# Optimization experiments

Hardware: AMD Instinct MI355X
Metric: run time of the kernel (lower is better)

## Reference

```python
import jax, jax.numpy as jnp
from jax import lax

D_MODEL = 1024
BATCH = 32
SEQ = 256
DEPTH = 4
DEC_BATCH = 4
DEC_SEQ = 4096
PAST_LEN = 256

GRID_W = 64
N_MIXERS = 3
D_INNER = D_MODEL
RMS_EPS = 1e-6
RWKV_HEAD = 64
RWKV_HEADS = D_INNER // RWKV_HEAD
DECAY_LORA = 64
ICL_LORA = 64
GN_EPS = 64e-5
HEAD_DIM = 64
N_HEADS = D_INNER // HEAD_DIM
KV_HEADS = 4
Q_PER_KV = N_HEADS // KV_HEADS
ROPE_FREQS = HEAD_DIM // 4
ROPE_BASE = 10000.0
Q_BLOCK = 128
ATTN_IN_COLS = (N_HEADS + 2 * KV_HEADS) * HEAD_DIM + D_INNER
CONV_W = 3
N_LAYERS_A = (DEPTH + 2) // 3
N_LAYERS_B = (DEPTH + 1) // 3
N_LAYERS_C = DEPTH // 3


def rmsnorm(x, w):
    x32 = x.astype(jnp.float32)
    y = x32 * lax.rsqrt(jnp.mean(x32 * x32, axis=-1, keepdims=True) + RMS_EPS)
    return (y * w.astype(jnp.float32)).astype(x.dtype)


def neighbours(x):
    z = jnp.zeros_like(x[:, :1])
    prev = jnp.concatenate([z, x[:, :-1]], axis=1)
    nxt = jnp.concatenate([x[:, 1:], z], axis=1)
    return prev, nxt


def axial_rope_tables(rows):
    row = jnp.repeat(jnp.arange(rows), GRID_W)
    col = jnp.tile(jnp.arange(GRID_W), rows)
    inv = ROPE_BASE ** (-jnp.arange(ROPE_FREQS, dtype=jnp.float32) / ROPE_FREQS)
    ang = jnp.stack([row, col], axis=-1).astype(jnp.float32)[:, :, None] * inv
    return jnp.cos(ang), jnp.sin(ang)


def rope2d(x, cos, sin):
    xa = x.astype(jnp.float32).reshape(x.shape[:-1] + (2, 2, ROPE_FREQS))
    x1, x2 = xa[..., 0, :], xa[..., 1, :]
    c, s = cos[:, None], sin[:, None]
    out = jnp.stack([x1 * c - x2 * s, x2 * c + x1 * s], axis=-2)
    return out.reshape(x.shape).astype(x.dtype)


def block_attention(q, k, v):
    b, s = q.shape[:2]
    nb = s // Q_BLOCK
    qb = q.reshape(b, nb, Q_BLOCK, KV_HEADS, Q_PER_KV, HEAD_DIM).swapaxes(0, 1)
    scale = HEAD_DIM ** -0.5

    def one_block(qi):
        sc = jnp.einsum('bqkgd,btkd->bkgqt', qi, k).astype(jnp.float32) * scale
        pr = jax.nn.softmax(sc, axis=-1).astype(v.dtype)
        return jnp.einsum('bkgqt,btkd->bqkgd', pr, v)

    o = lax.map(one_block, qb)
    return o.swapaxes(0, 1).reshape(b, s, N_HEADS * HEAD_DIM)


def bidir_delta_scan(r, w, k, v, kk, a, s0):
    def orient(t):
        return jnp.concatenate([t[:, :, :1], jnp.flip(t[:, :, 1:], axis=1)], axis=2)

    xs = tuple(jnp.moveaxis(orient(t), 1, 0) for t in (r, w, k, v, kk, a))

    def step(S, inp):
        r_t, w_t, k_t, v_t, kk_t, a_t = inp
        sa = jnp.einsum('bdhvk,bdhk->bdhv', S, -kk_t)
        S = (S * w_t[..., None, :] + sa[..., None] * (kk_t * a_t)[..., None, :]
             + v_t[..., None] * k_t[..., None, :])
        return S, jnp.einsum('bdhvk,bdhk->bdhv', S, r_t)

    s_final, ys = lax.scan(step, s0, xs)
    return orient(jnp.moveaxis(ys, 0, 1)), s_final


def rwkv_mixer(h, p, j, s0):
    b, s, _ = h.shape
    prev, nxt = neighbours(h)
    xx = 0.5 * (prev + nxt) - h
    xs = h[:, :, None, :] + xx[:, :, None, :] * p['rwkv_mu'][j]
    rkvg = jnp.einsum('bsmd,mde->bsme', xs[:, :, :4], p['rwkv_w_in'][j])
    r, k, v, g = rkvg[:, :, 0], rkvg[:, :, 1], rkvg[:, :, 2], rkvg[:, :, 3]
    xw, xa = xs[:, :, 4], xs[:, :, 5]
    lw = p['rwkv_decay0'][j] + jnp.einsum(
        'bszr,zre->bsze', jnp.tanh(jnp.einsum('bsd,zdr->bszr', xw, p['rwkv_decay1'][j])), p['rwkv_decay2'][j])
    decay = jnp.exp(-jnp.exp(-jax.nn.softplus(-lw.astype(jnp.float32)) - 0.5))
    icl = jax.nn.sigmoid((p['rwkv_icl0'][j] + jnp.einsum(
        'bszr,zre->bsze', jnp.einsum('bsd,zdr->bszr', xa, p['rwkv_icl1'][j]), p['rwkv_icl2'][j])).astype(jnp.float32))

    def heads(t):
        return t.reshape(t.shape[:-1] + (RWKV_HEADS, RWKV_HEAD)).astype(jnp.float32)

    kk = heads(k * p['rwkv_k_k'][j])
    kk = kk / jnp.maximum(jnp.sqrt(jnp.sum(kk * kk, axis=-1, keepdims=True)), 1e-12)
    k_dir = k[:, :, None].astype(jnp.float32) * (1.0 + (icl - 1.0) * p['rwkv_k_a'][j].astype(jnp.float32))
    r_h, v_h, k_h, w_h, a_h = heads(r), heads(v), heads(k_dir), heads(decay), heads(icl)

    def two(t):
        return jnp.broadcast_to(t[:, :, None], (b, s, 2) + t.shape[2:])

    y, s_final = bidir_delta_scan(two(r_h), w_h, k_h, two(v_h), two(kk), a_h, s0)
    y = y.sum(axis=2)
    mu = jnp.mean(y, axis=-1, keepdims=True)
    var = jnp.mean(jnp.square(y - mu), axis=-1, keepdims=True)
    y = ((y - mu) * lax.rsqrt(var + GN_EPS)).reshape(b, s, D_INNER)
    y = y * p['rwkv_gn_w'][j].astype(jnp.float32) + p['rwkv_gn_b'][j].astype(jnp.float32)
    bonus = (jnp.sum(r_h[:, :, None] * k_h * p['rwkv_r_k'][j].astype(jnp.float32), axis=-1, keepdims=True)
             * v_h[:, :, None]).sum(axis=2).reshape(b, s, D_INNER)
    out = ((y + bonus) * jax.nn.silu(g.astype(jnp.float32))).astype(h.dtype)
    return out @ p['rwkv_w_out'][j], s_final.astype(h.dtype)


def attn_qkvg(h, p, j):
    b, s, _ = h.shape
    nq, nk = N_HEADS * HEAD_DIM, KV_HEADS * HEAD_DIM
    proj = h @ p['attn_w_in'][j]
    q = rmsnorm(proj[..., :nq].reshape(b, s, N_HEADS, HEAD_DIM), p['attn_q_norm'][j])
    k = rmsnorm(proj[..., nq:nq + nk].reshape(b, s, KV_HEADS, HEAD_DIM), p['attn_k_norm'][j])
    v = proj[..., nq + nk:nq + 2 * nk].reshape(b, s, KV_HEADS, HEAD_DIM)
    g = proj[..., nq + 2 * nk:]
    return q, k, v, g


def attn_context(h, p, j):
    q, k, v, g = attn_qkvg(h, p, j)
    o = block_attention(q, k, v)
    return (o * jax.nn.silu(g)) @ p['attn_w_out'][j], (k, v)


def attn_latent(h, p, j, k_ctx, v_ctx, cos, sin):
    q, k, v, g = attn_qkvg(h, p, j)
    q, k = rope2d(q, cos, sin), rope2d(k, cos, sin)
    k_all = jnp.concatenate([k, k_ctx.astype(k.dtype)], axis=1)
    v_all = jnp.concatenate([v, v_ctx.astype(v.dtype)], axis=1)
    o = block_attention(q, k_all, v_all)
    return (o * jax.nn.silu(g)) @ p['attn_w_out'][j]


def conv_mixer(h, p, j):
    proj = h @ p['conv_w_in'][j]
    bg, cg, u, g = jnp.split(proj, 4, axis=-1)
    u = cg * u
    prev, nxt = neighbours(u)
    w = p['conv_w'][j]
    u = prev * w[0] + u * w[1] + nxt * w[2] + p['conv_b'][j]
    return (bg * u * jax.nn.silu(g)) @ p['conv_w_out'][j]


def sublayer(x, cond, p, i, mixer_fn):
    ada = jax.nn.silu(cond) @ p['w_ada'][i] + p['b_ada'][i]
    shift, scale, gate = jnp.split(ada[:, None, :], 3, axis=-1)
    h = rmsnorm(x, p['norm_pre'][i]) * (1.0 + scale) + shift
    m, extra = mixer_fn(h)
    return x + gate * rmsnorm(m, p['norm_post'][i]), extra


def setup_inputs(seed: int = 0) -> dict:
    key = jax.random.key(seed)
    ks = iter(jax.random.split(key, 64))
    D, E = D_MODEL, D_INNER

    def nrm(shape, scale):
        return jax.random.normal(next(ks), shape, jnp.float32) * scale

    def uni(shape):
        return jax.random.uniform(next(ks), shape, jnp.float32)

    return {
        'x_prompt': nrm((BATCH, SEQ, D), 1.0),
        'x_sample': nrm((DEC_BATCH, DEC_SEQ, D), 1.0),
        'state_rwkv': nrm((DEC_BATCH, N_LAYERS_A, 2, RWKV_HEADS, RWKV_HEAD, RWKV_HEAD), 0.3),
        'cache_k': nrm((DEC_BATCH, N_LAYERS_B, PAST_LEN, KV_HEADS, HEAD_DIM), 1.0),
        'cache_v': nrm((DEC_BATCH, N_LAYERS_B, PAST_LEN, KV_HEADS, HEAD_DIM), 1.0),
        'c': nrm((DEC_BATCH, D), 1.0),
        'c_ctx': nrm((D,), 1.0),
        'norm_pre': 1.0 + nrm((DEPTH, D), 0.02),
        'norm_post': 1.0 + nrm((DEPTH, D), 0.02),
        'w_ada': nrm((DEPTH, D, 3 * D), 0.5 * D ** -0.5),
        'b_ada': nrm((DEPTH, 3 * D), 0.02),
        'rwkv_mu': uni((N_LAYERS_A, 6, D)),
        'rwkv_w_in': nrm((N_LAYERS_A, 4, D, E), D ** -0.5),
        'rwkv_decay0': nrm((N_LAYERS_A, 2, E), 0.5),
        'rwkv_decay1': nrm((N_LAYERS_A, 2, D, DECAY_LORA), D ** -0.5),
        'rwkv_decay2': nrm((N_LAYERS_A, 2, DECAY_LORA, E), 0.3 * DECAY_LORA ** -0.5),
        'rwkv_icl0': nrm((N_LAYERS_A, 2, E), 0.5),
        'rwkv_icl1': nrm((N_LAYERS_A, 2, D, ICL_LORA), D ** -0.5),
        'rwkv_icl2': nrm((N_LAYERS_A, 2, ICL_LORA, E), 0.3 * ICL_LORA ** -0.5),
        'rwkv_k_k': 0.85 + nrm((N_LAYERS_A, E), 0.02),
        'rwkv_k_a': 1.0 + nrm((N_LAYERS_A, E), 0.02),
        'rwkv_r_k': nrm((N_LAYERS_A, RWKV_HEADS, RWKV_HEAD), 0.1),
        'rwkv_gn_w': 1.0 + nrm((N_LAYERS_A, E), 0.02),
        'rwkv_gn_b': nrm((N_LAYERS_A, E), 0.02),
        'rwkv_w_out': nrm((N_LAYERS_A, E, D), E ** -0.5),
        'attn_w_in': nrm((N_LAYERS_B, D, ATTN_IN_COLS), D ** -0.5),
        'attn_q_norm': 1.0 + nrm((N_LAYERS_B, HEAD_DIM), 0.02),
        'attn_k_norm': 1.0 + nrm((N_LAYERS_B, HEAD_DIM), 0.02),
        'attn_w_out': nrm((N_LAYERS_B, E, D), E ** -0.5),
        'conv_w_in': nrm((N_LAYERS_C, D, 4 * E), D ** -0.5),
        'conv_w': nrm((N_LAYERS_C, CONV_W, E), CONV_W ** -0.5),
        'conv_b': nrm((N_LAYERS_C, E), 0.02),
        'conv_w_out': nrm((N_LAYERS_C, E, D), E ** -0.5),
    }


def reference(x_prompt, x_sample, state_rwkv, cache_k, cache_v, c, c_ctx,
              norm_pre, norm_post, w_ada, b_ada,
              rwkv_mu, rwkv_w_in, rwkv_decay0, rwkv_decay1, rwkv_decay2,
              rwkv_icl0, rwkv_icl1, rwkv_icl2, rwkv_k_k, rwkv_k_a, rwkv_r_k,
              rwkv_gn_w, rwkv_gn_b, rwkv_w_out,
              attn_w_in, attn_q_norm, attn_k_norm, attn_w_out,
              conv_w_in, conv_w, conv_b, conv_w_out):
# ... rest of the reference not shown
```

## Files before the change

kernel.hip:

```cpp
#include <hip/hip_runtime.h>
#include <hip/hip_cooperative_groups.h>
#include <cstdio>
namespace cg = cooperative_groups;

typedef unsigned short bf16_t;
using bf16x8 = __attribute__((ext_vector_type(8))) short;
using f32x16 = __attribute__((ext_vector_type(16))) float;
using u32x4 = __attribute__((ext_vector_type(4))) unsigned;
using u32x2 = __attribute__((ext_vector_type(2))) unsigned;

#define NT 512
#ifndef REP_GEMM
#define REP_GEMM 1
#endif
#ifndef REP_SCAN
#define REP_SCAN 1
#endif
#ifndef REP_ATTN
#define REP_ATTN 1
#endif
#ifndef REP_SYNC
#define REP_SYNC 1
#endif
#define DI __device__ __forceinline__
// ... 264 lines not shown
        for (int i = 0; i < 2; ++i) { const int id = tid + 512 * i; rb[i] = *(const u32x4*)(Bt + (size_t)(n0 + (id >> 3)) * 1024 + k1 + (id & 7) * 8); }
      }
#pragma unroll
      for (int ks = 0; ks < 4; ++ks) {
        const int kc_ = ks * 2 + h;
        const bf16x8 a0 = *(const bf16x8*)(cur + swz(wm * 64 + r, kc_));
        const bf16x8 a1 = *(const bf16x8*)(cur + swz(wm * 64 + 32 + r, kc_));
        const bf16x8 b0 = *(const bf16x8*)(cur + 32768 + swz(wn * 64 + r, kc_));
        const bf16x8 b1 = *(const bf16x8*)(cur + 32768 + swz(wn * 64 + 32 + r, kc_));
        acc[0][0] = MFMA32(a0, b0, acc[0][0]); acc[0][1] = MFMA32(a0, b1, acc[0][1]);
        acc[1][0] = MFMA32(a1, b0, acc[1][0]); acc[1][1] = MFMA32(a1, b1, acc[1][1]);
      }
      if (kt < 15) {
        st_half<SHIFT>(nxt, arow, tid & 7, raw, smu, k1 + akc);
        st_half<SHIFT>(nxt, arow + 2, tid & 7, raw2, smu, k1 + akc);
#pragma unroll
        for (int i = 0; i < 2; ++i) { const int id = tid + 512 * i; *(u32x4*)(nxt + 32768 + swz(id >> 3, id & 7)) = rb[i]; }
      }
      __syncthreads();
    }
    }
#pragma unroll
    for (int mi = 0; mi < 2; ++mi)
#pragma unroll
      for (int ni = 0; ni < 2; ++ni)
#pragma unroll
        for (int i = 0; i < 16; ++i) {
          const int row = wm * 64 + mi * 32 + (i & 3) + 8 * (i >> 2) + 4 * h, col = wn * 64 + ni * 32 + r;
          Cs[row * 132 + col] = acc[mi][ni][i];
        }
    __syncthreads();
    if (EPI == 0) {
#pragma unroll
      for (int i = 0; i < 8; ++i) {
        const int id = tid + 512 * i, row = id >> 4, cc = (id & 15) * 8;
        float4 v0 = *(const float4*)(Cs + row * 132 + cc), v1 = *(const float4*)(Cs + row * 132 + cc + 4);
        if (rw && nt == 32) { v0.x = tanhf(v0.x); v0.y = tanhf(v0.y); v0.z = tanhf(v0.z); v0.w = tanhf(v0.w); v1.x = tanhf(v1.x); v1.y = tanhf(v1.y); v1.z = tanhf(v1.z); v1.w = tanhf(v1.w); }
        u32x4 o; o[0] = pack2(v0.x, v0.y); o[1] = pack2(v0.z, v0.w); o[2] = pack2(v1.x, v1.y); o[3] = pack2(v1.z, v1.w);
        if (rw && nt >= 32) *(u32x4*)((bf16_t*)(p.ws + WS_HID) + (size_t)(m0 + row) * 256 + (nt - 32) * 128 + cc) = o;
        else *(u32x4*)(dst + (size_t)(nt >> 3) * SLOT_ELEMS + (size_t)(m0 + row) * 1024 + (nt & 7) * 128 + cc) = o;
      }
    } else {
      const int row = tid & 255, hh = tid >> 8; const int t = m0 + row;
      float x[64];
#pragma unroll
      for (int q = 0; q < 16; ++q) { const float4 v = *(const float4*)(Cs + row * 132 + hh * 64 + 4 * q); x[4 * q] = v.x; x[4 * q + 1] = v.y; x[4 * q + 2] = v.z; x[4 * q + 3] = v.w; }
      bf16_t* slots = (bf16_t*)(p.ws + WS_SLOT);
      const int L = g ? 4096 : 256, Ltot = g ? 4352 : 256;
      const int b = g ? (t >> 12) : (t >> 8), s = t & (L - 1);
      if (nt < 10) {
        int vz = 0; asm volatile("" : "+v"(vz));
        const float* nw = (nt < 8 ? p.in[26] : p.in[27]) + vz;
        float ss = 0.f;
#pragma unroll
        for (int d = 0; d < 64; ++d) ss += x[d] * x[d];
        const float rs = rsqrtf(ss * (1.f / 64.f) + 1e-6f);
#pragma unroll
        for (int d = 0; d < 64; ++d) x[d] *= rs * nw[d];
        if (g == 0 && nt >= 8) {
          float* ck = p.out + OUT_CK + (size_t)t * 256 + ((nt - 8) * 2 + hh) * 64;
#pragma unroll
          for (int q = 0; q < 16; ++q) *(float4*)(ck + 4 * q) = make_float4(x[4 * q], x[4 * q + 1], x[4 * q + 2], x[4 * q + 3]);
        }
        if (g == 1) {
          const float2* rope = (const float2*)(p.ws + WS_ROPE);
          const int ri = s >> 6, ci = s & 63;
#pragma unroll
          for (int f = 0; f < 16; ++f) {
            const float2 cr = rope[ri * 16 + f]; const float x1 = x[f], x2 = x[16 + f];
            x[f] = x1 * cr.x - x2 * cr.y; x[16 + f] = x2 * cr.x + x1 * cr.y;
            const float2 cc = rope[ci * 16 + f]; const float y1 = x[32 + f], y2 = x[48 + f];
            x[32 + f] = y1 * cc.x - y2 * cc.y; x[48 + f] = y2 * cc.x + y1 * cc.y;
          }
        }
        bf16_t* dq = nt < 8 ? slots + 2 * SLOT_ELEMS + (size_t)t * 1024 + (nt * 2 + hh) * 64
                            : slots + 4 * SLOT_ELEMS + ((size_t)b * Ltot + s) * 256 + ((nt - 8) * 2 + hh) * 64;
#pragma unroll
        for (int q = 0; q < 8; ++q) { u32x4 o; o[0] = pack2(x[8 * q], x[8 * q + 1]); o[1] = pack2(x[8 * q + 2], x[8 * q + 3]); o[2] = pack2(x[8 * q + 4], x[8 * q + 5]); o[3] = pack2(x[8 * q + 6], x[8 * q + 7]); *(u32x4*)(dq + 8 * q) = o; }
      } else if (nt < 12) {
        const int kvh = (nt - 10) * 2 + hh;
        if (g == 0) {
          float* cv = p.out + OUT_CV + (size_t)t * 256 + kvh * 64;
#pragma unroll
          for (int q = 0; q < 16; ++q) *(float4*)(cv + 4 * q) = make_float4(x[4 * q], x[4 * q + 1], x[4 * q + 2], x[4 * q + 3]);
        }
        bf16_t* vt = slots + 4 * SLOT_ELEMS + SLOT_ELEMS / 2 + ((size_t)(b * 4 + kvh) * 64) * Ltot + s;
        { size_t vo = 0;
#pragma unroll
        for (int d = 0; d < 64; ++d) { vt[vo] = (bf16_t)f2bf(x[d]); vo += Ltot; asm volatile("" : "+v"(vo)); } }
      } else {
        bf16_t* dg = slots + 3 * SLOT_ELEMS + (size_t)t * 1024 + (nt - 12) * 128 + hh * 64;
#pragma unroll
        for (int q = 0; q < 8; ++q) { u32x4 o; o[0] = pack2(x[8 * q], x[8 * q + 1]); o[1] = pack2(x[8 * q + 2], x[8 * q + 3]); o[2] = pack2(x[8 * q + 4], x[8 * q + 5]); o[3] = pack2(x[8 * q + 6], x[8 * q + 7]); *(u32x4*)(dg + 8 * q) = o; }
      }
    }
    __syncthreads();
  }
}

DI u32x4 cat8(const u32x2 lo, const u32x2 hi) { u32x4 v; v[0] = lo[0]; v[1] = lo[1]; v[2] = hi[0]; v[3] = hi[1]; return v; }
DI void phase_scan(const P& p, int g, int jl, unsigned char* lds) {
  const int tid = otid(), lane = tid & 63, wave = tid >> 6, r = lane & 31, h = lane >> 5;
  const int L = g ? 4096 : 256, B = g ? 4 : 32, nsc = L >> 5;
  float* sR = (float*)lds; float* sW = sR + 2048; float* sKD = sW + 2048; float* sKK = sKD + 2048; float* sKKA = sKK + 2048;
  bf16_t* sHW = (bf16_t*)(lds + 40960); bf16_t* sHA = (bf16_t*)(lds + 45568);
  bf16_t* oAL = (bf16_t*)(lds + 50176); bf16_t* oRH = (bf16_t*)(lds + 54784); bf16_t* oBE = (bf16_t*)(lds + 59392); bf16_t* oGA = (bf16_t*)(lds + 64000);
  bf16_t* oBEt = (bf16_t*)(lds + 68608); bf16_t* oGAt = (bf16_t*)(lds + 73728); bf16_t* oUt = (bf16_t*)(lds + 78848); bf16_t* oZt = (bf16_t*)(lds + 83968);
  float* Bm = (float*)(lds + 89088); float* RHS = (float*)(lds + 93696); float* lamC = (float*)(lds + 101888); float* sP = (float*)(lds + 102144);
  unsigned char* frag = lds + 104192;
  const bf16_t* slots = (const bf16_t*)(p.ws + WS_SLOT);
  const bf16_t* Rg = slots + 1 * SLOT_ELEMS; const bf16_t* Kg = slots + 2 * SLOT_ELEMS; const bf16_t* Vg = slots + 3 * SLOT_ELEMS;
  const bf16_t* hid = (const bf16_t*)(p.ws + WS_HID);
  float* bon = (float*)(p.ws + WS_BON);
  const int ntasks = B * 32;
  for (int task = blockIdx.x; task < ntasks; task += gridDim.x) {
    const int z = task & 1, head = (task >> 1) & 15, b = task >> 5;
    bf16_t* Yg = (bf16_t*)(p.ws + WS_SLOT) + (z ? 0 : 5) * SLOT_ELEMS;
    const int mat = (wave >> 1) & 1, ntt = wave & 1;
    unsigned char* lfr = lds + 110336 + (wave & 3) * 4096;
    if (wave >= 4) {
      const float* W2 = (mat ? p.in[18] : p.in[15]) + (size_t)(jl * 2 + z) * 65536 + head * 64 + 32 * ntt + r;
#pragma unroll
      for (int kk = 0; kk < 4; ++kk) { u32x4 pk;
#pragma unroll
        for (int j = 0; j < 4; ++j) pk[j] = pack2(W2[(size_t)(16 * kk + 8 * h + 2 * j) * 1024], W2[(size_t)(16 * kk + 8 * h + 2 * j + 1) * 1024]);
        *(u32x4*)(lfr + (kk * 64 + lane) * 16) = pk; }
    }
    const float bias = (mat ? p.in[16] : p.in[13])[(jl * 2 + z) * 1024 + head * 64 + 32 * ntt + r];
    const float kkc = p.in[19][jl * 1024 + head * 64 + lane], kac = p.in[20][jl * 1024 + head * 64 + lane], rkc = p.in[21][jl * 1024 + head * 64 + lane];
    f32x16 st0, st1;
#pragma unroll
    for (int q = 0; q < 16; ++q) { st0[q] = 0.f; st1[q] = 0.f; }
    const size_t stbase = ((((size_t)(b * 2 + jl) * 2 + z) * 16 + head) * 64 + (32 * (wave & 1) + r)) * 64;
    if (g && wave < 2) {
#pragma unroll
      for (int gq = 0; gq < 4; ++gq) {
        const float4 s0 = *(const float4*)(p.in[2] + stbase + 8 * gq + 4 * h), s1 = *(const float4*)(p.in[2] + stbase + 32 + 8 * gq + 4 * h);
        st0[4 * gq] = s0.x; st0[4 * gq + 1] = s0.y; st0[4 * gq + 2] = s0.z; st0[4 * gq + 3] = s0.w;
        st1[4 * gq] = s1.x; st1[4 * gq + 1] = s1.y; st1[4 * gq + 2] = s1.z; st1[4 * gq + 3] = s1.w;
      }
    }
    u32x4 pre[5];
    const int ht = tid - 256;
#define SCAN_LOAD(sc_)                                                                                    \
    { const int ht2 = otid() - 256;                                                                       \
    _Pragma("unroll") for (int i = 0; i < 5; ++i) {                                                       \
      const int id = ht2 + 256 * i;                                                                       \
      const int arr = id >> 8, s = (id >> 3) & 31, cc = (id & 7) * 8;                                     \
      const int tl = z ? (L - 1 - ((sc_) * 32 + s)) : ((sc_) * 32 + s);                                   \
      const size_t tok = (size_t)b * L + tl;                                                              \
      if (arr < 3) pre[i] = *(const u32x4*)((arr == 0 ? Rg : (arr == 1 ? Kg : Vg)) + tok * 1024 + head * 64 + cc); \
      else pre[i] = *(const u32x4*)(hid + tok * 256 + (arr - 3) * 128 + z * 64 + cc);                     \
    } }
#define SOLVE_ROWS(T0, T1)                                                                                \
    _Pragma("unroll") for (int t = (T0); t < (T1); ++t) {                                                 \
      if (t + 1 < 32) {                                                                                   \
        nrhs = RHo[(t + 1) * 64];                                                                         \
        _Pragma("unroll") for (int i4 = 0; i4 < (t + 4) / 4; ++i4) { const f4v q4 = *(const __attribute__((address_space(3))) f4v*)(Bmo + (t + 1) * 36 + 4 * i4); nb8[i4] = make_float4(q4[0], q4[1], q4[2], q4[3]); } \
      }                                                                                                   \
      float a0s = crhs, a1s = 0.f, a2s = 0.f, a3s = 0.f;                                                  \
      _Pragma("unroll") for (int i4 = 0; i4 < (t + 3) / 4; ++i4) {                                        \
        a0s -= cb[i4].x * zv[4 * i4]; a1s -= cb[i4].y * zv[4 * i4 + 1]; a2s -= cb[i4].z * zv[4 * i4 + 2]; a3s -= cb[i4].w * zv[4 * i4 + 3]; } \
      zv[t] = (a0s + a1s) + (a2s + a3s);                                                                  \
      asm volatile("" : "+v"(zv[t]) :: "memory");                                                         \
      crhs = nrhs;                                                                                        \
      _Pragma("unroll") for (int i4 = 0; i4 < 8; ++i4) cb[i4] = nb8[i4];                                  \
    }
    typedef float f4v __attribute__((ext_vector_type(4)));
    if (wave >= 4) { SCAN_LOAD(0) }
    for (int sc = -1; sc < nsc; ++sc) {
      const bool st_on = sc >= 0, hl_on = sc + 1 < nsc;
      bf16_t* oUc = (bf16_t*)(lds + ((sc & 1) ? 126720 : 78848));
      bf16_t* oUn = (bf16_t*)(lds + ((sc & 1) ? 78848 : 126720));
      f32x16 y0;
      const int vloc = 32 * (wave & 1) + r;
      if (st_on) {
      {
        const int k = lane, tq = wave;
        float wq[4];
#pragma unroll
        for (int j = 0; j < 4; ++j) wq[j] = sW[(4 * tq + j) * 64 + k];
        sP[tq * 64 + k] = (wq[0] * wq[1]) * (wq[2] * wq[3]);
        __syncthreads();
        float lam = 1.f;
#pragma unroll
        for (int q = 0; q < 7; ++q) { const float pq = sP[q * 64 + k]; lam *= (q < tq) ? pq : 1.f; }
        u32x2 bt, gt; float nb[4], gg[4];
#pragma unroll
        for (int j = 0; j < 4; ++j) {
          const int t = 4 * tq + j;
          const float lamp = lam; lam = lamp * wq[j];
          const float inv = __builtin_amdgcn_rcpf(lam);
          const float al = lamp * sKK[t * 64 + k], be = sKKA[t * 64 + k] * inv, ga = sKD[t * 64 + k] * inv, rh = lam * sR[t * 64 + k];
          oAL[t * 72 + k] = (bf16_t)f2bf(al); oRH[t * 72 + k] = (bf16_t)f2bf(rh); oBE[t * 72 + k] = (bf16_t)f2bf(be); oGA[t * 72 + k] = (bf16_t)f2bf(ga);
          nb[j] = -be; gg[j] = ga;
        }
        bt[0] = pack2(nb[0], nb[1]); bt[1] = pack2(nb[2], nb[3]); gt[0] = pack2(gg[0], gg[1]); gt[1] = pack2(gg[2], gg[3]);
        *(u32x2*)(oBEt + k * 40 + 4 * tq) = bt; *(u32x2*)(oGAt + k * 40 + 4 * tq) = gt;
        if (tq == 7) lamC[k] = lam;
      }
      __syncthreads();
      {
      const int tid = otid(), lane = tid & 63, wave = tid >> 6, r = lane & 31, h = lane >> 5; (void)r; (void)h; (void)lane; (void)wave;
      if (wave < 4) {
        const bf16_t* As = (wave & 1) ? oGA : oBE; const bf16_t* Bs = (wave < 2) ? oAL : oRH;
        f32x16 x;
#pragma unroll
        for (int q = 0; q < 16; ++q) x[q] = 0.f;
#pragma unroll
        for (int s = 0; s < 4; ++s) { const bf16x8 a = *(const bf16x8*)(As + r * 72 + 16 * s + 8 * h); const bf16x8 bb = *(const bf16x8*)(Bs + r * 72 + 16 * s + 8 * h); x = MFMA32(a, bb, x); }
#pragma unroll
        for (int q = 0; q < 16; ++q) { const int i = (q & 3) + 8 * (q >> 2) + 4 * h; const bool keep = (wave < 2) ? (i < r) : (i <= r); x[q] = keep ? x[q] : 0.f; }
        if (wave == 0) {
#pragma unroll
          for (int gq = 0; gq < 4; ++gq) *(float4*)(Bm + r * 36 + 8 * gq + 4 * h) = make_float4(x[4 * gq], x[4 * gq + 1], x[4 * gq + 2], x[4 * gq + 3]);
        } else {
          const float sg = (wave == 2) ? -1.f : 1.f;
#pragma unroll
          for (int s = 0; s < 2; ++s) { u32x4 pk;
#pragma unroll
            for (int j = 0; j < 4; ++j) pk[j] = pack2(sg * x[8 * s + 2 * j], sg * x[8 * s + 2 * j + 1]);
            *(u32x4*)(frag + (((wave - 1) * 2 + s) * 64 + lane) * 16) = pk; }
        }
      }
      }
      __syncthreads();
      if (wave < 2) {
        f32x16 a0;
#pragma unroll
        for (int q = 0; q < 16; ++q) { a0[q] = 0.f; y0[q] = 0.f; }
#pragma unroll
        for (int kb = 0; kb < 2; ++kb)
#pragma unroll
          for (int s = 0; s < 2; ++s) {
            u32x4 pk;
#pragma unroll
            for (int j = 0; j < 4; ++j) pk[j] = kb ? pack2(st1[8 * s + 2 * j], st1[8 * s + 2 * j + 1]) : pack2(st0[8 * s + 2 * j], st0[8 * s + 2 * j + 1]);
            const bf16x8 sf = __builtin_bit_cast(bf16x8, pk);
            const int ko = 32 * kb + 16 * s + 4 * h;
            const u32x4 aa = cat8(*(const u32x2*)(oAL + r * 72 + ko), *(const u32x2*)(oAL + r * 72 + ko + 8));
            const u32x4 ar = cat8(*(const u32x2*)(oRH + r * 72 + ko), *(const u32x2*)(oRH + r * 72 + ko + 8));
            a0 = MFMA32(__builtin_bit_cast(bf16x8, aa), sf, a0);
            y0 = MFMA32(__builtin_bit_cast(bf16x8, ar), sf, y0);
          }
#pragma unroll
        for (int s = 0; s < 2; ++s) {
          const bf16x8 fg = *(const bf16x8*)(frag + ((0 * 2 + s) * 64 + lane) * 16);
          const bf16x8 fpg = *(const bf16x8*)(frag + ((2 * 2 + s) * 64 + lane) * 16);
          const u32x4 ub = cat8(*(const u32x2*)(oUc + vloc * 40 + 16 * s + 4 * h), *(const u32x2*)(oUc + vloc * 40 + 16 * s + 4 * h + 8));
          a0 = MFMA32(fg, __builtin_bit_cast(bf16x8, ub), a0);
          y0 = MFMA32(fpg, __builtin_bit_cast(bf16x8, ub), y0);
        }
#pragma unroll
        for (int q = 0; q < 16; ++q) RHS[((q & 3) + 8 * (q >> 2) + 4 * h) * 64 + vloc] = a0[q];
        float* park = (float*)(lds + 131840) + wave * 3072 + lane * 4;
#pragma unroll
        for (int gq = 0; gq < 4; ++gq) {
          *(float4*)(park + gq * 256) = make_float4(st0[4 * gq], st0[4 * gq + 1], st0[4 * gq + 2], st0[4 * gq + 3]);
          *(float4*)(park + 1024 + gq * 256) = make_float4(st1[4 * gq], st1[4 * gq + 1], st1[4 * gq + 2], st1[4 * gq + 3]);
          *(float4*)(park + 2048 + gq * 256) = make_float4(y0[4 * gq], y0[4 * gq + 1], y0[4 * gq + 2], y0[4 * gq + 3]);
        }
      }
      }
      float zv[32]; float4 cb[8], nb8[8]; float crhs = 0.f, nrhs = 0.f;
#pragma unroll
      for (int t = 0; t < 32; ++t) zv[t] = 0.f;
#pragma unroll
      for (int q = 0; q < 8; ++q) { cb[q] = make_float4(0.f, 0.f, 0.f, 0.f); nb8[q] = make_float4(0.f, 0.f, 0.f, 0.f); }
      const __attribute__((address_space(3))) float* Bmo = (const __attribute__((address_space(3))) float*)(unsigned)(unsigned long long)Bm;
      const __attribute__((address_space(3))) float* RHo = (const __attribute__((address_space(3))) float*)(unsigned)(unsigned long long)(RHS + vloc);
      asm volatile("" : "+v"(Bmo), "+v"(RHo));
      if (wave < 2 && st_on) crhs = RHo[0];
      if (wave < 2) { if (st_on) { SOLVE_ROWS(0, 10) } }
      else if (wave >= 4 && hl_on) {
#pragma unroll
        for (int i = 0; i < 5; ++i) {
          const int id = ht + 256 * i; const int arr = id >> 8, s = (id >> 3) & 31, cc = (id & 7) * 8;
          const u32x4 u = pre[i];
          if (arr < 2) { float* d = (arr == 0 ? sR : sKD) + s * 64 + cc;
            *(float4*)d = make_float4(bflo(u[0]), bfhi(u[0]), bflo(u[1]), bfhi(u[1])); *(float4*)(d + 4) = make_float4(bflo(u[2]), bfhi(u[2]), bflo(u[3]), bfhi(u[3])); }
          else if (arr == 2) {
#pragma unroll
            for (int j = 0; j < 4; ++j) { oUn[(cc + 2 * j) * 40 + s] = (bf16_t)(u[j] & 0xffffu); oUn[(cc + 2 * j + 1) * 40 + s] = (bf16_t)(u[j] >> 16); }
          } else *(u32x4*)((arr == 3 ? sHW : sHA) + s * 72 + cc) = u;
        }
        if (sc + 2 < nsc) { SCAN_LOAD(sc + 2) }
      }
      __syncthreads();
      if (wave < 2) { if (st_on) { SOLVE_ROWS(10, 21) } }
      else if (wave >= 4 && hl_on) {
        f32x16 acc;
#pragma unroll
        for (int i = 0; i < 16; ++i) acc[i] = 0.f;
        const bf16_t* sH = mat ? sHA : sHW;
#pragma unroll
        for (int kk = 0; kk < 4; ++kk) { const bf16x8 a = *(const bf16x8*)(sH + r * 72 + 16 * kk + 8 * h); const bf16x8 bw = *(const bf16x8*)(lfr + (kk * 64 + lane) * 16); acc = MFMA32(a, bw, acc); }
#pragma unroll
        for (int i = 0; i < 16; ++i) {
          const int srow = (i & 3) + 8 * (i >> 2) + 4 * h, c = 32 * ntt + r;
          const float xv = acc[i] + bias;
          const float sg = __builtin_amdgcn_rcpf(1.f + __expf(-xv));
          if (mat == 0) sW[srow * 64 + c] = __expf(-0.60653065971263342f * sg);
          else sKKA[srow * 64 + c] = sg;
        }
      }
      __syncthreads();
      if (wave < 2) { if (st_on) {
        SOLVE_ROWS(21, 32)
        if (h == 0) {
#pragma unroll
          for (int q = 0; q < 4; ++q) { u32x4 o;
#pragma unroll
            for (int j = 0; j < 4; ++j) o[j] = pack2(zv[8 * q + 2 * j], zv[8 * q + 2 * j + 1]);
            *(u32x4*)(oZt + vloc * 40 + 8 * q) = o; }
        } } }
      else if (wave >= 4 && hl_on) {
#pragma unroll
        for (int i = 0; i < 8; ++i) {
          const int s = (wave - 4) + 4 * i; const int c = lane;
          const float kraw = sKD[s * 64 + c], a = sKKA[s * 64 + c], rr = sR[s * 64 + c];
          const float pk = kraw * kkc; const float ss = wave_sum(pk * pk);
          const float kk = pk * rsqrtf(fmaxf(ss, 1e-24f));
          const float kd = kraw * (1.f + (a - 1.f) * kac);
          const float bs = wave_sum(rr * kd * rkc);
          sKD[s * 64 + c] = kd; sKK[s * 64 + c] = kk; sKKA[s * 64 + c] = kk * a;
          if (c == 0) { const int tl = z ? (L - 1 - ((sc + 1) * 32 + s)) : ((sc + 1) * 32 + s); bon[(((size_t)b * L + tl) * 16 + head) * 2 + z] = bs; }
        }
      }
      __syncthreads();
      if (st_on) {
      {
      const int tid = otid(), lane = tid & 63, wave = tid >> 6, r = lane & 31, h = lane >> 5; (void)r; (void)h; (void)lane; (void)wave;
      if (wave < 2) {
        { const float* park = (const float*)(lds + 131840) + wave * 3072 + lane * 4;
#pragma unroll
          for (int gq = 0; gq < 4; ++gq) {
            const float4 a = *(const float4*)(park + gq * 256), bq = *(const float4*)(park + 1024 + gq * 256), cq = *(const float4*)(park + 2048 + gq * 256);
            st0[4 * gq] = a.x; st0[4 * gq + 1] = a.y; st0[4 * gq + 2] = a.z; st0[4 * gq + 3] = a.w;
            st1[4 * gq] = bq.x; st1[4 * gq + 1] = bq.y; st1[4 * gq + 2] = bq.z; st1[4 * gq + 3] = bq.w;
            y0[4 * gq] = cq.x; y0[4 * gq + 1] = cq.y; y0[4 * gq + 2] = cq.z; y0[4 * gq + 3] = cq.w;
          } }
#pragma unroll
        for (int s = 0; s < 2; ++s) {
          const bf16x8 ub = *(const bf16x8*)(oUc + vloc * 40 + 16 * s + 8 * h), zb = *(const bf16x8*)(oZt + vloc * 40 + 16 * s + 8 * h);
          const bf16x8 g0 = *(const bf16x8*)(oGAt + r * 40 + 16 * s + 8 * h), g1 = *(const bf16x8*)(oGAt + (32 + r) * 40 + 16 * s + 8 * h);
          const bf16x8 b0 = *(const bf16x8*)(oBEt + r * 40 + 16 * s + 8 * h), b1 = *(const bf16x8*)(oBEt + (32 + r) * 40 + 16 * s + 8 * h);
          st0 = MFMA32(g0, ub, st0); st0 = MFMA32(b0, zb, st0);
          st1 = MFMA32(g1, ub, st1); st1 = MFMA32(b1, zb, st1);
          const bf16x8 fpb = *(const bf16x8*)(frag + ((1 * 2 + s) * 64 + lane) * 16);
          const u32x4 z8 = cat8(*(const u32x2*)(oZt + vloc * 40 + 16 * s + 4 * h), *(const u32x2*)(oZt + vloc * 40 + 16 * s + 4 * h + 8));
          y0 = MFMA32(fpb, __builtin_bit_cast(bf16x8, z8), y0);
        }
#pragma unroll
        for (int gq = 0; gq < 4; ++gq) {
          const float4 l0 = *(const float4*)(lamC + 8 * gq + 4 * h), l1 = *(const float4*)(lamC + 32 + 8 * gq + 4 * h);
          st0[4 * gq] *= l0.x; st0[4 * gq + 1] *= l0.y; st0[4 * gq + 2] *= l0.z; st0[4 * gq + 3] *= l0.w;
          st1[4 * gq] *= l1.x; st1[4 * gq + 1] *= l1.y; st1[4 * gq + 2] *= l1.z; st1[4 * gq + 3] *= l1.w;
        }
#pragma unroll
        for (int q = 0; q < 16; ++q) {
          const int t = (q & 3) + 8 * (q >> 2) + 4 * h; const int tl = z ? (L - 1 - (sc * 32 + t)) : (sc * 32 + t);
          Yg[((size_t)b * L + tl) * 1024 + head * 64 + vloc] = (bf16_t)f2bf(y0[q]);
        }
      }
      }
      __syncthreads();
      }
    }
#undef SOLVE_ROWS
#undef SCAN_LOAD
    if (g == 0 && wave < 2) {
#pragma unroll
      for (int gq = 0; gq < 4; ++gq) {
        *(float4*)(p.out + OUT_ST + stbase + 8 * gq + 4 * h) = make_float4(st0[4 * gq], st0[4 * gq + 1], st0[4 * gq + 2], st0[4 * gq + 3]);
        *(float4*)(p.out + OUT_ST + stbase + 32 + 8 * gq + 4 * h) = make_float4(st1[4 * gq], st1[4 * gq + 1], st1[4 * gq + 2], st1[4 * gq + 3]);
      }
    }
    __syncthreads();
  }
}

DI void phase_rwkv_combine(const P& p, int g, int jl) {
  const int T = g ? 16384 : 8192;
  const int tid = otid(); const int lane = tid & 63, wave = tid >> 6;
  bf16_t* slots = (bf16_t*)(p.ws + WS_SLOT);
  const float* bon = (const float*)(p.ws + WS_BON);
  for (int t = blockIdx.x * 8 + wave; t < T; t += gridDim.x * 8) {
    const size_t o = (size_t)t * 1024 + 16 * lane; const int head = lane >> 2;
    float y[16], v[16], gg[16];
#pragma unroll
    for (int q = 0; q < 2; ++q) {
      const u32x4 a = *(const u32x4*)(slots + 5 * SLOT_ELEMS + o + 8 * q), bq = *(const u32x4*)(slots + 0 * SLOT_ELEMS + o + 8 * q);
      const u32x4 vq = *(const u32x4*)(slots + 3 * SLOT_ELEMS + o + 8 * q), gq = *(const u32x4*)(slots + 4 * SLOT_ELEMS + o + 8 * q);
#pragma unroll
      for (int i = 0; i < 4; ++i) { y[8 * q + 2 * i] = bflo(a[i]) + bflo(bq[i]); y[8 * q + 2 * i + 1] = bfhi(a[i]) + bfhi(bq[i]);
        v[8 * q + 2 * i] = bflo(vq[i]); v[8 * q + 2 * i + 1] = bfhi(vq[i]); gg[8 * q + 2 * i] = bflo(gq[i]); gg[8 * q + 2 * i + 1] = bfhi(gq[i]); }
    }
    float s = 0.f;
#pragma unroll
    for (int i = 0; i < 16; ++i) s += y[i];
    const float mean = quad_sum(s) * (1.f / 64.f);
    float vs = 0.f;
#pragma unroll
    for (int i = 0; i < 16; ++i) { const float d = y[i] - mean; vs += d * d; }
    const float rstd = rsqrtf(quad_sum(vs) * (1.f / 64.f) + 64e-5f);
    const float bs = bon[((size_t)t * 16 + head) * 2] + bon[((size_t)t * 16 + head) * 2 + 1];
    const float* gw = p.in[22] + jl * 1024 + 16 * lane; const float* gb = p.in[23] + jl * 1024 + 16 * lane;
    float ov[16];
#pragma unroll
    for (int i = 0; i < 16; ++i) ov[i] = ((y[i] - mean) * rstd * gw[i] + gb[i] + bs * v[i]) * silu(gg[i]);
#pragma unroll
    for (int q = 0; q < 2; ++q) { u32x4 w; w[0] = pack2(ov[8 * q], ov[8 * q + 1]); w[1] = pack2(ov[8 * q + 2], ov[8 * q + 3]); w[2] = pack2(ov[8 * q + 4], ov[8 * q + 5]); w[3] = pack2(ov[8 * q + 6], ov[8 * q + 7]);
      *(u32x4*)(slots + 4 * SLOT_ELEMS + o + 8 * q) = w; }
  }
}

DI void phase_conv(const P& p, int g) {
  const int T = g ? 16384 : 8192, Lmask = g ? 4095 : 255;
  bf16_t* slots = (bf16_t*)(p.ws + WS_SLOT);
  const bf16_t* BG = slots + 2 * SLOT_ELEMS; const bf16_t* CG = slots + 3 * SLOT_ELEMS; const bf16_t* U = slots + 4 * SLOT_ELEMS; const bf16_t* G = slots + 5 * SLOT_ELEMS;
  bf16_t* O = slots;
  for (int e = blockIdx.x * NT + otid(); e < T * 128; e += gridDim.x * NT) {
    const int t = e >> 7, c = (e & 127) * 8; const size_t o = (size_t)t * 1024 + c; const int tl = t & Lmask;
    const u32x4 zz = {0u, 0u, 0u, 0u};
    const u32x4 c1 = *(const u32x4*)(CG + o), u1 = *(const u32x4*)(U + o);
    const u32x4 c0 = tl != 0 ? *(const u32x4*)(CG + o - 1024) : zz, u0 = tl != 0 ? *(const u32x4*)(U + o - 1024) : zz;
    const u32x4 c2 = tl != Lmask ? *(const u32x4*)(CG + o + 1024) : zz, u2 = tl != Lmask ? *(const u32x4*)(U + o + 1024) : zz;
    const u32x4 bg = *(const u32x4*)(BG + o), gg = *(const u32x4*)(G + o);
    const float* cw = p.in[30]; const float* cb = p.in[31];
    u32x4 w;
#pragma unroll
    for (int i = 0; i < 4; ++i) {
      const int ch = c + 2 * i;
      const float lo = bflo(bg[i]) * (cw[ch] * bflo(c0[i]) * bflo(u0[i]) + cw[1024 + ch] * bflo(c1[i]) * bflo(u1[i]) + cw[2048 + ch] * bflo(c2[i]) * bflo(u2[i]) + cb[ch]) * silu(bflo(gg[i]));
      const float hi = bfhi(bg[i]) * (cw[ch + 1] * bfhi(c0[i]) * bfhi(u0[i]) + cw[1024 + ch + 1] * bfhi(c1[i]) * bfhi(u1[i]) + cw[2048 + ch + 1] * bfhi(c2[i]) * bfhi(u2[i]) + cb[ch + 1]) * silu(bfhi(gg[i]));
      w[i] = pack2(lo, hi);
    }
    *(u32x4*)(O + o) = w;
  }
}

DI void phase_attn(const P& p, int g, unsigned char* lds) {
  const int tid = otid(), lane = tid & 63, wave = tid >> 6, r = lane & 31, h = lane >> 5;
  const int L = g ? 4096 : 256, Ltot = g ? 4352 : 256, B = g ? 4 : 32;
  const int nq = L >> 6, ntasks = B * 4 * nq, nkt = Ltot >> 6;
  bf16_t* slots = (bf16_t*)(p.ws + WS_SLOT);
  bf16_t* Q = slots + 2 * SLOT_ELEMS; const bf16_t* G = slots + 3 * SLOT_ELEMS;
  const bf16_t* Kb = slots + 4 * SLOT_ELEMS; const bf16_t* Vt = Kb + SLOT_ELEMS / 2;
  const float SC = 0.125f * 1.4426950408889634f;
  for (int task = blockIdx.x; task < ntasks; task += gridDim.x) {
    const int qt = task % nq, kvh = (task / nq) & 3, b = task / (nq * 4);
    const int head = kvh * 4 + (wave >> 1); const int q0 = qt * 64 + (wave & 1) * 32;
    const size_t tok = (size_t)b * L + q0 + r;
    bf16x8 qf[4];
#pragma unroll
    for (int ds = 0; ds < 4; ++ds) qf[ds] = *(const bf16x8*)(Q + tok * 1024 + head * 64 + ds * 16 + h * 8);
    float m = -1e30f, lsum = 0.f;
    f32x16 O0, O1;
#pragma unroll
    for (int i = 0; i < 16; ++i) { O0[i] = 0.f; O1[i] = 0.f; }
    const int lrow = tid >> 3, lc = (tid & 7) * 8;
    const bf16_t* gK = Kb + ((size_t)b * Ltot + lrow) * 256 + kvh * 64 + lc;
    const bf16_t* gV = Vt + ((size_t)(b * 4 + kvh) * 64 + lrow) * Ltot + lc;
    u32x4 rk = *(const u32x4*)gK, rv = *(const u32x4*)gV;
    *(u32x4*)(lds + lrow * 144 + lc * 2) = rk; *(u32x4*)(lds + 9216 + lrow * 144 + lc * 2) = rv;
    __syncthreads();
    for (int kt = 0; kt < nkt; ++kt) {
      const unsigned char* cur = lds + (kt & 1) * 18432; unsigned char* nxt = lds + ((kt + 1) & 1) * 18432;
// ... 202 lines not shown
```

Before: 4.918 ms.

## Split triangular solve across half-waves with two-step lookahead prefetch

Changes the per-chunk forward-substitution solve so that the two 32-lane halves of each wave each own half of the solved vector. Each half does half of the dot-product work for a row, and the partial sums are combined with a cross-half reduction. The solve also prefetches matrix rows and right-hand sides two steps ahead instead of one, and rebalances the row split across the three barrier phases from 10/11/11 to 6/18/8. Register use for zv and the coefficient buffers drops, but every row now pays for a cross-lane reduction on the serial dependency chain.

```diff
diff --git a/kernel.hip b/kernel.hip
--- a/kernel.hip
+++ b/kernel.hip
@@ -440,19 +440,21 @@
       if (arr < 3) pre[i] = *(const u32x4*)((arr == 0 ? Rg : (arr == 1 ? Kg : Vg)) + tok * 1024 + head * 64 + cc); \
       else pre[i] = *(const u32x4*)(hid + tok * 256 + (arr - 3) * 128 + z * 64 + cc);                     \
     } }
+#define NQ(t_) ((((t_) + 3) / 4 + 1) / 2)
 #define SOLVE_ROWS(T0, T1)                                                                                \
     _Pragma("unroll") for (int t = (T0); t < (T1); ++t) {                                                 \
-      if (t + 1 < 32) {                                                                                   \
-        nrhs = RHo[(t + 1) * 64];                                                                         \
-        _Pragma("unroll") for (int i4 = 0; i4 < (t + 4) / 4; ++i4) { const f4v q4 = *(const __attribute__((address_space(3))) f4v*)(Bmo + (t + 1) * 36 + 4 * i4); nb8[i4] = make_float4(q4[0], q4[1], q4[2], q4[3]); } \
+      if (t + 2 < 32) {                                                                                   \
+        n2rhs = RHo[(t + 2) * 64];                                                                        \
+        _Pragma("unroll") for (int q = 0; q < NQ(t + 2); ++q) { const f4v q4 = *(const __attribute__((address_space(3))) f4v*)(Bmo + (t + 2) * 36 + 8 * q); nc8[q] = make_float4(q4[0], q4[1], q4[2], q4[3]); } \
       }                                                                                                   \
-      float a0s = crhs, a1s = 0.f, a2s = 0.f, a3s = 0.f;                                                  \
-      _Pragma("unroll") for (int i4 = 0; i4 < (t + 3) / 4; ++i4) {                                        \
-        a0s -= cb[i4].x * zv[4 * i4]; a1s -= cb[i4].y * zv[4 * i4 + 1]; a2s -= cb[i4].z * zv[4 * i4 + 2]; a3s -= cb[i4].w * zv[4 * i4 + 3]; } \
-      zv[t] = (a0s + a1s) + (a2s + a3s);                                                                  \
-      asm volatile("" : "+v"(zv[t]) :: "memory");                                                         \
-      crhs = nrhs;                                                                                        \
-      _Pragma("unroll") for (int i4 = 0; i4 < 8; ++i4) cb[i4] = nb8[i4];                                  \
+      float a0s = crhs * mh, a1s = 0.f;                                                                   \
+      _Pragma("unroll") for (int q = 0; q < NQ(t); ++q) {                                                 \
+        a0s -= cb[q].x * zv[4 * q]; a1s -= cb[q].y * zv[4 * q + 1]; a0s -= cb[q].z * zv[4 * q + 2]; a1s -= cb[q].w * zv[4 * q + 3]; } \
+      float zt = xhalf_sum(a0s + a1s);                                                                    \
+      asm volatile("" : "+v"(zt) :: "memory");                                                            \
+      zv[4 * (t >> 3) + (t & 3)] = ((((t >> 2) & 1) == h)) ? zt : zv[4 * (t >> 3) + (t & 3)];             \
+      crhs = nrhs; nrhs = n2rhs;                                                                          \
+      _Pragma("unroll") for (int q = 0; q < 4; ++q) { cb[q] = nb8[q]; nb8[q] = nc8[q]; }                  \
     }
     typedef float f4v __attribute__((ext_vector_type(4)));
     if (wave >= 4) { SCAN_LOAD(0) }
@@ -550,16 +552,17 @@
         }
       }
       }
-      float zv[32]; float4 cb[8], nb8[8]; float crhs = 0.f, nrhs = 0.f;
-#pragma unroll
-      for (int t = 0; t < 32; ++t) zv[t] = 0.f;
-#pragma unroll
-      for (int q = 0; q < 8; ++q) { cb[q] = make_float4(0.f, 0.f, 0.f, 0.f); nb8[q] = make_float4(0.f, 0.f, 0.f, 0.f); }
-      const __attribute__((address_space(3))) float* Bmo = (const __attribute__((address_space(3))) float*)(unsigned)(unsigned long long)Bm;
+      float zv[16]; float4 cb[4], nb8[4], nc8[4]; float crhs = 0.f, nrhs = 0.f, n2rhs = 0.f;
+      const float mh = h ? 0.f : 1.f;
+#pragma unroll
+      for (int t = 0; t < 16; ++t) zv[t] = 0.f;
+#pragma unroll
+      for (int q = 0; q < 4; ++q) { cb[q] = make_float4(0.f, 0.f, 0.f, 0.f); nb8[q] = make_float4(0.f, 0.f, 0.f, 0.f); nc8[q] = make_float4(0.f, 0.f, 0.f, 0.f); }
+      const __attribute__((address_space(3))) float* Bmo = (const __attribute__((address_space(3))) float*)(unsigned)(unsigned long long)(Bm + 4 * h);
       const __attribute__((address_space(3))) float* RHo = (const __attribute__((address_space(3))) float*)(unsigned)(unsigned long long)(RHS + vloc);
       asm volatile("" : "+v"(Bmo), "+v"(RHo));
-      if (wave < 2 && st_on) crhs = RHo[0];
-      if (wave < 2) { if (st_on) { SOLVE_ROWS(0, 10) } }
+      if (wave < 2 && st_on) { crhs = RHo[0]; nrhs = RHo[64]; const f4v q4 = *(const __attribute__((address_space(3))) f4v*)(Bmo + 36); nb8[0] = make_float4(q4[0], q4[1], q4[2], q4[3]); }
+      if (wave < 2) { if (st_on) { SOLVE_ROWS(0, 6) } }
       else if (wave >= 4 && hl_on) {
 #pragma unroll
         for (int i = 0; i < 5; ++i) {
@@ -575,7 +578,7 @@
         if (sc + 2 < nsc) { SCAN_LOAD(sc + 2) }
       }
       __syncthreads();
-      if (wave < 2) { if (st_on) { SOLVE_ROWS(10, 21) } }
+      if (wave < 2) { if (st_on) { SOLVE_ROWS(6, 24) } }
       else if (wave >= 4 && hl_on) {
         f32x16 acc;
 #pragma unroll
@@ -594,14 +597,11 @@
       }
       __syncthreads();
       if (wave < 2) { if (st_on) {
-        SOLVE_ROWS(21, 32)
-        if (h == 0) {
-#pragma unroll
-          for (int q = 0; q < 4; ++q) { u32x4 o;
-#pragma unroll
-            for (int j = 0; j < 4; ++j) o[j] = pack2(zv[8 * q + 2 * j], zv[8 * q + 2 * j + 1]);
-            *(u32x4*)(oZt + vloc * 40 + 8 * q) = o; }
-        } } }
+        SOLVE_ROWS(24, 32)
+#pragma unroll
+        for (int q = 0; q < 4; ++q) { u32x2 o; o[0] = pack2(zv[4 * q], zv[4 * q + 1]); o[1] = pack2(zv[4 * q + 2], zv[4 * q + 3]);
+          *(u32x2*)(oZt + vloc * 40 + 4 * (2 * q + h)) = o; }
+        } }
       else if (wave >= 4 && hl_on) {
 #pragma unroll
         for (int i = 0; i < 8; ++i) {
```

New measurement: 4.818 ms. 2.0% less time.
